# Performance work log

Measured on AMD Instinct MI355X. Metric: run time of the kernel, lower is better.

## Reference

```python
"""Hybrid decoder trunk: DEPTH layers, each with a parallel-branch token mixer and a conv-gated MLP.

Each layer does the following.
  h   = RMSNorm_pre(x)
  One combined projection of h gives q/k/v for differential attention (A), q/k/v for three
  dilated sliding-window head groups (B), and two per-channel sigmoid gates.
  yA  = DiffAttn(h) @ W_A_out ; yB = DilatedMix(h) @ W_B_out
  x   = x + RMSNorm_post( (gA * yA + gB * yB) @ W_mix_out )
  x   = x + RMSNorm_post( ConvGLU(RMSNorm_pre(x)) )
Inputs: x (BATCH, SEQ, D_MODEL) float32; positions (BATCH, SEQ) int32; per-layer parameters stacked on
a leading DEPTH axis.
Output: (BATCH, SEQ, D_MODEL).
"""
import math
import jax, jax.numpy as jnp
from jax import lax
import numpy as np

D_MODEL = 1024
BATCH = 8
SEQ = 4096
DEPTH = 4

A_HEADS = 4
A_QK_DIM = 64
A_V_DIM = 2 * A_QK_DIM
A_WIDTH = A_HEADS * A_V_DIM
B_PAIRS = ((128, 1), (512, 4), (2048, 16))
B_GROUPS = len(B_PAIRS)
B_HEADS = 4
B_HEAD_DIM = 128
B_WIDTH = B_HEADS * B_HEAD_DIM
B_BLOCK = 128
Q_BLOCK = 128
A_Q_COLS = A_HEADS * 2 * A_QK_DIM
A_K_COLS = A_HEADS * 2 * A_QK_DIM
A_V_COLS = A_HEADS * A_V_DIM
B_COLS = B_GROUPS * B_WIDTH
GATE_COLS = 2 * D_MODEL
IN_COLS = A_Q_COLS + A_K_COLS + A_V_COLS + 3 * B_COLS + GATE_COLS
D_FF = 2816
CONV_WIDTH = 3
ROPE_THETA = 10000.0
NORM_EPS = 1e-6


def rms_norm(x, g):
    xf = x.astype(jnp.float32)
    y = xf * lax.rsqrt(jnp.mean(xf * xf, axis=-1, keepdims=True) + NORM_EPS)
    return (y * g.astype(jnp.float32)).astype(x.dtype)


def rope_tables(positions, dim):
    inv = ROPE_THETA ** (-jnp.arange(0, dim, 2, dtype=jnp.float32) / dim)
    ang = positions.astype(jnp.float32)[..., None] * inv
    return jnp.cos(ang)[:, :, None, None, :], jnp.sin(ang)[:, :, None, None, :]


def apply_rope(t, cos, sin):
    tf = t.astype(jnp.float32)
    t1, t2 = jnp.split(tf, 2, axis=-1)
    return jnp.concatenate([t1 * cos - t2 * sin, t2 * cos + t1 * sin], axis=-1).astype(t.dtype)


def diff_attention(q, k, v, lam):
    """q,k: (B,S,H,2,dqk); v: (B,S,H,dv). Causal, (softmax1 - lam*softmax2) @ v, swept in query blocks."""
    b, s, h, _, dqk = q.shape
    nq = s // Q_BLOCK
    scale = dqk ** -0.5
    qb = q.reshape(b, nq, Q_BLOCK, h, 2, dqk).transpose(1, 0, 2, 3, 4, 5)
    kpos = jnp.arange(s)

    def one_block(args):
        qi, i = args
        sc = jnp.einsum('bqhcd,bkhcd->bchqk', qi, k).astype(jnp.float32) * scale
        qpos = i * Q_BLOCK + jnp.arange(Q_BLOCK)
        causal = kpos[None, :] <= qpos[:, None]
        p = jax.nn.softmax(jnp.where(causal, sc, -jnp.inf), axis=-1)
        a = p[:, 0] - lam * p[:, 1]
        return jnp.einsum('bhqk,bkhd->bqhd', a.astype(v.dtype), v)

    o = lax.map(one_block, (qb, jnp.arange(nq)))
    return o.transpose(1, 0, 2, 3, 4).reshape(b, s, h, v.shape[-1])


def dilated_group(q, k, v, window, dil):
    """Causal dilated window attention: query t attends t, t-dil, ..., t-window.
    Keys are gathered by stride via residue classes mod dil; on each subsequence the pattern is a
    band of width window//dil, handled with (previous block, current block) key pairs.
    q,k,v: (B,S,H,D). Returns output (B,S,H,D) and log-sum-exp (B,S,H)."""
    b, s, h, d = q.shape
    L = s // dil
    nwin = window // dil
    nb = -(-L // B_BLOCK)
    Lp = nb * B_BLOCK

    def to_blocks(t):
        t = t.reshape(b, L, dil, h, d).transpose(0, 2, 1, 3, 4)
        t = jnp.pad(t, ((0, 0), (0, 0), (0, Lp - L), (0, 0), (0, 0)))
        return t.reshape(b, dil, nb, B_BLOCK, h, d)

    def with_prev(t):
        prev = jnp.pad(t[:, :, :-1], ((0, 0), (0, 0), (1, 0), (0, 0), (0, 0), (0, 0)))
        return jnp.concatenate([prev, t], axis=3)

    qb, kb, vb = to_blocks(q), to_blocks(k), to_blocks(v)
    kk, vv = with_prev(kb), with_prev(vb)
    sc = jnp.einsum('brnqhd,brnkhd->brnhqk', qb, kk).astype(jnp.float32) * (d ** -0.5)
    qi = jnp.arange(B_BLOCK)[:, None]
    kj = jnp.arange(2 * B_BLOCK)[None, :]
    rel = qi - kj + B_BLOCK
    kabs = jnp.arange(nb)[:, None, None] * B_BLOCK + kj - B_BLOCK
    valid = (rel >= 0) & (rel <= nwin) & (kabs >= 0)
    sc = jnp.where(valid[None, None, :, None], sc, -jnp.inf)
    m = jnp.max(sc, axis=-1, keepdims=True)
    p = jnp.exp(sc - m)
    den = jnp.sum(p, axis=-1, keepdims=True)
    o = jnp.einsum('brnhqk,brnkhd->brnqhd', (p / den).astype(v.dtype), vv)
    lse = (m + jnp.log(den))[..., 0].transpose(0, 1, 2, 4, 3)

    def from_blocks(t):
        t = t.reshape((b, dil, Lp) + t.shape[4:])[:, :, :L]
        t = jnp.moveaxis(t, 1, 2)
        return t.reshape((b, s) + t.shape[3:])

    return from_blocks(o), from_blocks(lse)


def causal_depthwise_conv(u, w, bias):
    """u: (B,S,C); w: (CONV_WIDTH,C), last tap = current position; bias: (C,)."""
    s = u.shape[1]
    up = jnp.pad(u, ((0, 0), (CONV_WIDTH - 1, 0), (0, 0)))
    out = sum(up[:, j:j + s] * w[j] for j in range(CONV_WIDTH))
    return out + bias


def setup_inputs(seed: int = 0) -> dict:
    key = jax.random.key(seed)
    ks = jax.random.split(key, 20)
    f32 = jnp.float32

    def nrm(k, shape, scale):
        return jax.random.normal(k, shape, f32) * scale

    def gain(k, shape):
        return 1.0 + 0.05 * jax.random.normal(k, shape, f32)

    x = jax.random.normal(ks[0], (BATCH, SEQ, D_MODEL), f32)
    offset = jax.random.randint(ks[1], (BATCH, 1), 0, 1024, dtype=jnp.int32)
    positions = (offset + jnp.arange(SEQ, dtype=jnp.int32)[None, :]).astype(jnp.int32)
    return {
        "x": x,
        "positions": positions,
        "pre_mix_g": gain(ks[2], (DEPTH, D_MODEL)),
        "w_in": nrm(ks[3], (DEPTH, D_MODEL, IN_COLS), D_MODEL ** -0.5),
        "diff_lambda": nrm(ks[4], (DEPTH, 4, A_QK_DIM), 0.1),
        "diff_head_g": gain(ks[5], (DEPTH, A_V_DIM)),
        "w_a_out": nrm(ks[6], (DEPTH, A_WIDTH, D_MODEL), A_WIDTH ** -0.5),
        "w_b_out": nrm(ks[7], (DEPTH, B_WIDTH, D_MODEL), B_WIDTH ** -0.5),
        "w_mix_out": nrm(ks[8], (DEPTH, D_MODEL, D_MODEL), D_MODEL ** -0.5),
        "post_mix_g": gain(ks[9], (DEPTH, D_MODEL)),
        "pre_ffn_g": gain(ks[10], (DEPTH, D_MODEL)),
        "w_up": nrm(ks[11], (DEPTH, D_MODEL, 2 * D_FF), D_MODEL ** -0.5),
        "conv_w": nrm(ks[12], (DEPTH, CONV_WIDTH, 2 * D_FF), CONV_WIDTH ** -0.5),
        "conv_b": nrm(ks[13], (DEPTH, 2 * D_FF), 0.01),
        "w_down": nrm(ks[14], (DEPTH, D_FF, D_MODEL), D_FF ** -0.5),
        "post_ffn_g": gain(ks[15], (DEPTH, D_MODEL)),
    }


def reference(x, positions, pre_mix_g, w_in, diff_lambda, diff_head_g, w_a_out, w_b_out,
              w_mix_out, post_mix_g, pre_ffn_g, w_up, conv_w, conv_b, w_down, post_ffn_g):
    b, s, _ = x.shape
    cos_a, sin_a = rope_tables(positions, A_QK_DIM)
    cos_b, sin_b = rope_tables(positions, B_HEAD_DIM)
    split_at = np.cumsum([A_Q_COLS, A_K_COLS, A_V_COLS, B_COLS, B_COLS, B_COLS]).tolist()

    for l in range(DEPTH):
        h = rms_norm(x, pre_mix_g[l])
        proj = h @ w_in[l]
        qa, ka, va, qb, kb, vb, gates = jnp.split(proj, split_at, axis=-1)

        qa = apply_rope(qa.reshape(b, s, A_HEADS, 2, A_QK_DIM), cos_a, sin_a)
        ka = apply_rope(ka.reshape(b, s, A_HEADS, 2, A_QK_DIM), cos_a, sin_a)
        va = va.reshape(b, s, A_HEADS, A_V_DIM)
        lam_init = 0.8 - 0.6 * math.exp(-0.3 * l)
        lv = diff_lambda[l].astype(jnp.float32)
        lam = jnp.exp(jnp.sum(lv[0] * lv[1])) - jnp.exp(jnp.sum(lv[2] * lv[3])) + lam_init
        oa = diff_attention(qa, ka, va, lam)
        oa = rms_norm(oa, diff_head_g[l]) * (1.0 - lam_init)
        ya = oa.reshape(b, s, A_WIDTH) @ w_a_out[l]

        qb = apply_rope(qb.reshape(b, s, B_GROUPS, B_HEADS, B_HEAD_DIM), cos_b, sin_b)
        kb = apply_rope(kb.reshape(b, s, B_GROUPS, B_HEADS, B_HEAD_DIM), cos_b, sin_b)
        vb = vb.reshape(b, s, B_GROUPS, B_HEADS, B_HEAD_DIM)
        outs, lses = [], []
        for g, (window, dil) in enumerate(B_PAIRS):
            o_g, lse_g = dilated_group(qb[:, :, g], kb[:, :, g], vb[:, :, g], window, dil)
            outs.append(o_g)
            lses.append(lse_g)
        wts = jax.nn.softmax(jnp.stack(lses, axis=0), axis=0)
        ob = jnp.einsum('gbsh,gbshd->bshd', wts.astype(x.dtype), jnp.stack(outs, axis=0))
        yb = ob.reshape(b, s, B_WIDTH) @ w_b_out[l]

        g_a, g_b = jnp.split(jax.nn.sigmoid(gates), 2, axis=-1)
        mix = (g_a * ya + g_b * yb) @ w_mix_out[l]
        x = x + rms_norm(mix, post_mix_g[l])

        h = rms_norm(x, pre_ffn_g[l])
        u = causal_depthwise_conv(h @ w_up[l], conv_w[l], conv_b[l])
        gate, val = jnp.split(u, 2, axis=-1)
        y = (jax.nn.gelu(gate, approximate=True) * val) @ w_down[l]
        x = x + rms_norm(y, post_ffn_g[l])
    return x
```

## Files before the change

kernel.hip:

```cpp
#include <hip/hip_runtime.h>
#include <hip/hip_cooperative_groups.h>
#include <cstdio>
#include <cstdint>
namespace cg = cooperative_groups;

#ifndef MK_SINGLE
#define MK_SINGLE 1
#endif

#ifndef MK_REP
#define MK_REP -1
#endif
#ifndef MK_ONLY
#define MK_ONLY -1
#endif
#define PH_EN(k) ((MK_ONLY) < 0 || (MK_ONLY) == (k))
#define LAS __attribute__((address_space(3)))
typedef unsigned short bf16_t;
typedef short bf16x8 __attribute__((ext_vector_type(8)));
typedef short s16x4 __attribute__((ext_vector_type(4)));
typedef float f32x4 __attribute__((ext_vector_type(4)));
typedef float f32x2 __attribute__((ext_vector_type(2)));
typedef unsigned u32x4 __attribute__((ext_vector_type(4)));
typedef unsigned u32x2 __attribute__((ext_vector_type(2)));
typedef __bf16 bf2_t __attribute__((ext_vector_type(2)));

constexpr int DM = 1024, NBATCH = 8, SEQ = 4096, DEPTH = 4, NTOK = NBATCH * SEQ, INC = 8192, DFF = 2816, UPC = 2 * DFF;
constexpr int PLD = INC + 64;
constexpr float EPS = 1e-6f;
constexpr float LOG2E = 1.4426950408889634f;
constexpr int NPH = 10;
constexpr int LDS_MAIN = 131072;
constexpr int LDS_BYTES = LDS_MAIN + 16;

constexpr size_t W_IN = 0, W_A = W_IN + (size_t)INC * DM * 2, W_B = W_A + (size_t)DM * 512 * 2, W_MIX = W_B + (size_t)DM * 512 * 2,
                 W_UP = W_MIX + (size_t)DM * DM * 2, W_DOWN = W_UP + (size_t)UPC * DM * 2, W_END = W_DOWN + (size_t)DM * DFF * 2;
constexpr size_t WS_BAR = (W_END + 255) & ~(size_t)255;
constexpr size_t WS_BAR_BYTES = 16384;
constexpr size_t WS_HB = WS_BAR + WS_BAR_BYTES;
constexpr size_t WS_CH = WS_HB + (size_t)NTOK * DM * 2;
constexpr size_t PER_TOK = 16896 + 2048 + 5120 + 48;

struct Params {
    const float* x_in; const int* pos; const float* pre_mix_g; const float* w_in; const float* diff_lambda; const float* diff_head_g;
    const float* w_a_out; const float* w_b_out; const float* w_mix_out; const float* post_mix_g; const float* pre_ffn_g;
    const float* w_up; const float* conv_w; const float* conv_b; const float* w_down; const float* post_ffn_g;
    float* out; unsigned char* ws;
    int Mc, nchunk, ph_lo, ph_hi;
};

__device__ __forceinline__ unsigned pack2(float a, float b) { f32x2 v = {a, b}; bf2_t r = __builtin_convertvector(v, bf2_t); return __builtin_bit_cast(unsigned, r); }
__device__ __forceinline__ float bflo(unsigned u) { return __uint_as_float(u << 16); }
__device__ __forceinline__ float bfhi(unsigned u) { return __uint_as_float(u & 0xffff0000u); }
__device__ __forceinline__ int opaque_tid() { int t = threadIdx.x; asm volatile("" : "+v"(t)); return t; }
__device__ __forceinline__ int opaque_bid() { int t = blockIdx.x; asm volatile("" : "+s"(t)); return t; }
__device__ __forceinline__ float wave_sum(float v) {
#pragma unroll
    for (int o = 32; o > 0; o >>= 1) v += __shfl_xor(v, o);
    return v;
}

namespace pg8 {
constexpr int BM = 256, BK = 64, HALF = 128, HTB = HALF * BK * 2, STAGE_BYTES = 8 * HTB, NXCD = 8, WGM = 8;
__device__ __forceinline__ int lds_byte(int r, int c) { const int st = (r >> 4) * 2 + (c >> 5), rr = r & 15, cc = c & 31, ob = rr * 64 + cc * 2; return st * 1024 + (ob ^ (((ob >> 9) & 1) << 5)); }
__device__ __forceinline__ void stage_rc(int b, int& R, int& C) { const int st = b / 1024, sb = b % 1024, swz = sb ^ (((sb >> 9) & 1) << 5); R = (st >> 1) * 16 + swz / 64; C = (st & 1) * 32 + (swz % 64) / 2; }
__device__ __forceinline__ int perm32(int rho) { const int n = rho >> 4, i = rho & 15; return 8 * (i >> 2) + 4 * n + (i & 3); }

struct Unit { int pm, pn; };
struct Gemm { const bf16_t* A; const bf16_t* Bt; int M, N, K, lda; };

struct StaticOrder {
    int nM, nN, nwg, G, c;
// ... 74 lines not shown
            PG8_BAR; PG8_WAIT_L(0); PG8_MMA(1, 0, At, B0); PG8_BAR; PG8_SCHED;
            PG8_STAGE(PG8_SB(1, 1), b3 + hstepB, voffB);
            PG8_WAIT_V(6); PG8_BAR; PG8_MMA(1, 1, At, B1); PG8_BAR;
        }
        E(acc, cur, wr, wc, fr, fq);
        if (!has_next) break;
#pragma unroll
        for (int a = 0; a < 2; ++a)
#pragma unroll
            for (int b = 0; b < 2; ++b)
#pragma unroll
                for (int m = 0; m < 4; ++m)
#pragma unroll
                    for (int n = 0; n < 2; ++n) acc[a][b][m][n] = (f32x4){0.f, 0.f, 0.f, 0.f};
        cur = nxt; cA = nA; cB = nB; ++ui;
    }
    PG8_WAIT_V(0);
    if (wr == 0) PG8_BAR;
    PG8_BAR;
#undef PG8_SA
#undef PG8_SB
#undef PG8_STAGE
#undef PG8_LDA
#undef PG8_LDB
#undef PG8_MMA
#undef PG8_WAIT_V
#undef PG8_WAIT_L
#undef PG8_BAR
#undef PG8_SCHED
}

struct EpiProj {
    static constexpr bool PERM = true, ROWPERM = false;
    bf16_t* O; const int* pos;
    __device__ __forceinline__ void operator()(const f32x4 (&acc)[2][2][4][2], const Unit& u, int wr, int wc, int fr, int fq) const {
        const int pn = u.pn;
        int type;
        if (pn < 4) type = 1; else if (pn < 6) type = 0; else if (pn < 18) type = 2; else if (pn < 24) type = 0; else type = 3;
        float inv[2][4];
#pragma unroll
        for (int bj = 0; bj < 2; ++bj)
#pragma unroll
            for (int i = 0; i < 4; ++i) inv[bj][i] = 0.f;
        if (type == 1 || type == 2) {
            const int dim = type == 1 ? 64 : 128;
            const float c1 = (type == 1 ? (2.f / 64.f) : (2.f / 128.f)) * 13.287712379549449f;
#pragma unroll
            for (int bj = 0; bj < 2; ++bj) {
                const int col = pn * 256 + bj * 128 + wc * 32 + 8 * fq; const int jf0 = (col & (dim - 1)) >> 1;
#pragma unroll
                for (int i = 0; i < 4; ++i) inv[bj][i] = __builtin_amdgcn_exp2f(-(float)(jf0 + i) * c1 - 2.651496129472319f);
            }
        }
#pragma unroll
        for (int ai = 0; ai < 2; ++ai)
#pragma unroll
            for (int m = 0; m < 4; ++m) {
                const int row = u.pm * 256 + ai * 128 + wr * 64 + m * 16 + fr;
                const float posf = (float)pos[row];
#pragma unroll
                for (int bj = 0; bj < 2; ++bj) {
                    const int col = pn * 256 + bj * 128 + wc * 32 + 8 * fq;
                    f32x4 v0 = acc[ai][bj][m][0], v1 = acc[ai][bj][m][1];
                    float v[8] = {v0[0], v0[1], v0[2], v0[3], v1[0], v1[1], v1[2], v1[3]};
                    if (type == 1 || type == 2) {
#pragma unroll
                        for (int i = 0; i < 4; ++i) {
                            float rev = posf * inv[bj][i]; rev -= __builtin_rintf(rev);
                            const float sn = __builtin_amdgcn_sinf(rev), cs = __builtin_amdgcn_cosf(rev);
                            const float x1 = v[2 * i], x2 = v[2 * i + 1];
                            v[2 * i] = x1 * cs - x2 * sn; v[2 * i + 1] = x2 * cs + x1 * sn;
                        }
                    } else if (type == 3) {
#pragma unroll
                        for (int i = 0; i < 8; ++i) v[i] = __builtin_amdgcn_rcpf(1.f + __builtin_amdgcn_exp2f(-v[i] * LOG2E));
                    }
                    u32x4 o = {pack2(v[0], v[1]), pack2(v[2], v[3]), pack2(v[4], v[5]), pack2(v[6], v[7])};
                    *(u32x4*)(O + (size_t)row * PLD + col) = o;
                }
            }
    }
};
struct EpiBf16 {
    static constexpr bool PERM = true, ROWPERM = false;
    bf16_t* O; int ldc;
    __device__ __forceinline__ void operator()(const f32x4 (&acc)[2][2][4][2], const Unit& u, int wr, int wc, int fr, int fq) const {
#pragma unroll
        for (int ai = 0; ai < 2; ++ai)
#pragma unroll
            for (int m = 0; m < 4; ++m) {
                const int row = u.pm * 256 + ai * 128 + wr * 64 + m * 16 + fr;
#pragma unroll
                for (int bj = 0; bj < 2; ++bj) {
                    const int col = u.pn * 256 + bj * 128 + wc * 32 + 8 * fq;
                    f32x4 v0 = acc[ai][bj][m][0], v1 = acc[ai][bj][m][1];
                    u32x4 o = {pack2(v0[0], v0[1]), pack2(v0[2], v0[3]), pack2(v1[0], v1[1]), pack2(v1[2], v1[3])};
                    *(u32x4*)(O + (size_t)row * ldc + col) = o;
// ... 21 lines not shown
                    if (MODE == 1) { const u32x4 zo = *zp;
                        r[0] += bflo(zo[0]); r[1] += bfhi(zo[0]); r[2] += bflo(zo[1]); r[3] += bfhi(zo[1]);
                        r[4] += bflo(zo[2]); r[5] += bfhi(zo[2]); r[6] += bflo(zo[3]); r[7] += bfhi(zo[3]); }
                    u32x4 o = {pack2(r[0], r[1]), pack2(r[2], r[3]), pack2(r[4], r[5]), pack2(r[6], r[7])};
                    *zp = o;
                }
            }
    }
};
struct EpiF32 {
    static constexpr bool PERM = false, ROWPERM = false;
    float* C; int ldc;
    __device__ __forceinline__ void operator()(const f32x4 (&acc)[2][2][4][2], const Unit& u, int wr, int wc, int fr, int fq) const {
#pragma unroll
        for (int ai = 0; ai < 2; ++ai)
#pragma unroll
            for (int m = 0; m < 4; ++m) {
                float* rowp = C + (size_t)(u.pm * 256 + ai * 128 + wr * 64 + m * 16 + fr) * ldc + u.pn * 256 + wc * 32 + 4 * fq;
#pragma unroll
                for (int bj = 0; bj < 2; ++bj)
#pragma unroll
                    for (int n = 0; n < 2; ++n) *(f32x4*)(rowp + bj * 128 + n * 16) = acc[ai][bj][m][n];
            }
    }
};

__device__ __forceinline__ float gelu_tanh_e(float x) {
    const float t = 0.7978845608028654f * (x + 0.044715f * x * x * x);
    return x * __builtin_amdgcn_rcpf(1.f + __builtin_amdgcn_exp2f(-2.f * LOG2E * t));
}
__device__ __forceinline__ float dpp_shr1(float v) { return __builtin_bit_cast(float, __builtin_amdgcn_update_dpp(0, __builtin_bit_cast(int, v), 0x111, 0xf, 0xf, true)); }
struct EpiConvGlu {
    static constexpr bool PERM = true, ROWPERM = true;
    bf16_t* Aout; bf16_t* edge; const float* cw; const float* cb;
    __device__ __forceinline__ void operator()(const f32x4 (&acc)[2][2][4][2], const Unit& u, int wr, int wc, int fr, int fq) const {
#pragma unroll
        for (int bj = 0; bj < 2; ++bj) {
            const int col = u.pn * 256 + bj * 128 + wc * 32 + 8 * fq;
            const int ch = col >> 1;
            f32x4 wg[3], wv[3];
#pragma unroll
            for (int t = 0; t < 3; ++t) { wg[t] = *(const f32x4*)(cw + t * UPC + ch); wv[t] = *(const f32x4*)(cw + t * UPC + DFF + ch); }
            const f32x4 bg = *(const f32x4*)(cb + ch), bv = *(const f32x4*)(cb + DFF + ch);
#pragma unroll
            for (int ai = 0; ai < 2; ++ai) {
                const int tok0 = u.pm * 256 + ai * 128 + wr * 64;
                f32x4 G[4], V[4];
#pragma unroll
                for (int m = 0; m < 4; ++m) { const f32x4 a0 = acc[ai][bj][m][0], a1 = acc[ai][bj][m][1];
                    G[m] = (f32x4){a0[0], a0[2], a1[0], a1[2]}; V[m] = (f32x4){a0[1], a0[3], a1[1], a1[3]}; }
                f32x4 Gp3, Gp2, Vp3, Vp2;
#pragma unroll
                for (int k = 0; k < 4; ++k) { Gp3[k] = dpp_shr1(G[3][k]); Gp2[k] = dpp_shr1(G[2][k]); Vp3[k] = dpp_shr1(V[3][k]); Vp2[k] = dpp_shr1(V[2][k]); }
                bf16_t* eb = edge + (size_t)(tok0 >> 6) * 4 * UPC + col;
                if (fr == 0) {
#pragma unroll
                    for (int m = 0; m < 2; ++m) { u32x4 o = {pack2(G[m][0], V[m][0]), pack2(G[m][1], V[m][1]), pack2(G[m][2], V[m][2]), pack2(G[m][3], V[m][3])}; *(u32x4*)(eb + (size_t)m * UPC) = o; }
                }
                if (fr == 15) {
#pragma unroll
                    for (int m = 2; m < 4; ++m) { u32x4 o = {pack2(G[m][0], V[m][0]), pack2(G[m][1], V[m][1]), pack2(G[m][2], V[m][2]), pack2(G[m][3], V[m][3])}; *(u32x4*)(eb + (size_t)m * UPC) = o; }
                }
#pragma unroll
                for (int m = 0; m < 4; ++m) {
                    const f32x4 g1 = (m >= 1) ? G[m >= 1 ? m - 1 : 0] : Gp3, g2 = (m >= 2) ? G[m >= 2 ? m - 2 : 0] : (m == 1 ? Gp3 : Gp2);
                    const f32x4 v1 = (m >= 1) ? V[m >= 1 ? m - 1 : 0] : Vp3, v2 = (m >= 2) ? V[m >= 2 ? m - 2 : 0] : (m == 1 ? Vp3 : Vp2);
                    const f32x4 cg_ = wg[0] * g2 + wg[1] * g1 + wg[2] * G[m] + bg;
                    const f32x4 cv_ = wv[0] * v2 + wv[1] * v1 + wv[2] * V[m] + bv;
                    u32x2 o = {pack2(gelu_tanh_e(cg_[0]) * cv_[0], gelu_tanh_e(cg_[1]) * cv_[1]), pack2(gelu_tanh_e(cg_[2]) * cv_[2], gelu_tanh_e(cg_[3]) * cv_[3])};
                    *(u32x2*)(Aout + (size_t)(tok0 + 4 * fr + m) * DFF + ch) = o;
                }
            }
        }
    }
};
}

__device__ __forceinline__ void convert_matrix(const float* __restrict__ src, bf16_t* __restrict__ dst, int K, int N, int kind, const float* __restrict__ rowg, float rowmul,
                                               int tile0, int ntiles_total_before, int& item, int stride, LAS float* tile) {
    const int nTk = K / 64, nT = (N / 64) * nTk;
    const int tid = opaque_tid();
    while (item < ntiles_total_before + nT) {
// ... 8 lines not shown
#pragma unroll
            for (int i = 0; i < 8; ++i) { const int kl = kl0 + 8 * i, k = tk * 64 + kl;
                float v = src[(size_t)k * N + no] * cs;
                if (rowg) v *= rowg[(kind == 1) ? (k & 127) : k] * rowmul;
                tile[kl * 65 + nl] = v; }
        }
        __syncthreads();
        {
            const int kl = tid & 63, nl0 = tid >> 6;
#pragma unroll
            for (int i = 0; i < 8; ++i) { const int nl = nl0 + 8 * i;
                const unsigned pk = pack2(tile[kl * 65 + nl], 0.f);
                dst[(size_t)(tn * 64 + nl) * K + tk * 64 + kl] = (bf16_t)(pk & 0xffffu); }
        }
        __syncthreads();
        item += stride;
    }
    (void)tile0;
}

__device__ void convert_weights(const Params& p, int l, LAS unsigned char* lds) {
    LAS float* tile = (LAS float*)lds;
    unsigned char* ws = p.ws;
    int item = opaque_bid(); const int stride = gridDim.x; int before = 0;
    const float lam_init = 0.8f - 0.6f * __expf(-0.3f * (float)l);
    convert_matrix(p.w_in + (size_t)l * DM * INC, (bf16_t*)(ws + W_IN), DM, INC, 0, p.pre_mix_g + l * DM, 1.f, 0, before, item, stride, tile); before += (INC / 64) * (DM / 64);
    convert_matrix(p.w_a_out + (size_t)l * 512 * DM, (bf16_t*)(ws + W_A), 512, DM, 1, p.diff_head_g + l * 128, 1.f - lam_init, 0, before, item, stride, tile); before += (DM / 64) * (512 / 64);
    convert_matrix(p.w_b_out + (size_t)l * 512 * DM, (bf16_t*)(ws + W_B), 512, DM, 2, nullptr, 1.f, 0, before, item, stride, tile); before += (DM / 64) * (512 / 64);
    convert_matrix(p.w_mix_out + (size_t)l * DM * DM, (bf16_t*)(ws + W_MIX), DM, DM, 2, nullptr, 1.f, 0, before, item, stride, tile); before += (DM / 64) * (DM / 64);
    convert_matrix(p.w_up + (size_t)l * DM * UPC, (bf16_t*)(ws + W_UP), DM, UPC, 4, p.pre_ffn_g + l * DM, 1.f, 0, before, item, stride, tile); before += (UPC / 64) * (DM / 64);
    convert_matrix(p.w_down + (size_t)l * DFF * DM, (bf16_t*)(ws + W_DOWN), DFF, DM, 2, nullptr, 1.f, 0, before, item, stride, tile);
}

__device__ void rowpass(const float* __restrict__ xsrc, const bf16_t* __restrict__ add, const float* __restrict__ g, float* __restrict__ xdst, bf16_t* __restrict__ hb, int rows) {
    const int tid = opaque_tid(); const int lane = tid & 63, wv = tid >> 6;
    constexpr int NR = 2;
    const int rstride = gridDim.x * 8;
    for (int r0 = opaque_bid() * 8 + wv; r0 < rows; r0 += rstride * NR) {
        f32x4 xv[NR][4]; u32x2 avr[NR][4];
#pragma unroll
        for (int q = 0; q < NR; ++q) { const int r = r0 + q * rstride;
            if (r < rows) {
#pragma unroll
                for (int i = 0; i < 4; ++i) xv[q][i] = *(const f32x4*)(xsrc + (size_t)r * DM + i * 256 + lane * 4);
                if (add) {
#pragma unroll
                    for (int i = 0; i < 4; ++i) avr[q][i] = *(const u32x2*)(add + (size_t)r * DM + i * 256 + lane * 4);
                }
            } }
#pragma unroll
        for (int q = 0; q < NR; ++q) { const int r = r0 + q * rstride;
            if (r < rows) {
                if (add) {
                    f32x4 av[1][4];
#pragma unroll
                    for (int i = 0; i < 4; ++i) av[0][i] = (f32x4){bflo(avr[q][i][0]), bfhi(avr[q][i][0]), bflo(avr[q][i][1]), bfhi(avr[q][i][1])};
                    float ss = 0.f;
#pragma unroll
                    for (int i = 0; i < 4; ++i) ss += av[0][i][0] * av[0][i][0] + av[0][i][1] * av[0][i][1] + av[0][i][2] * av[0][i][2] + av[0][i][3] * av[0][i][3];
                    ss = wave_sum(ss);
                    const float rs = __builtin_amdgcn_rsqf(ss * (1.f / DM) + EPS);
#pragma unroll
                    for (int i = 0; i < 4; ++i) { const f32x4 gv = *(const f32x4*)(g + i * 256 + lane * 4);
                        xv[q][i] = xv[q][i] + av[0][i] * gv * rs;
                        *(f32x4*)(xdst + (size_t)r * DM + i * 256 + lane * 4) = xv[q][i]; }
                }
                if (hb) {
                    float ss = 0.f;
#pragma unroll
                    for (int i = 0; i < 4; ++i) ss += xv[q][i][0] * xv[q][i][0] + xv[q][i][1] * xv[q][i][1] + xv[q][i][2] * xv[q][i][2] + xv[q][i][3] * xv[q][i][3];
                    ss = wave_sum(ss);
                    const float rs = __builtin_amdgcn_rsqf(ss * (1.f / DM) + EPS);
#pragma unroll
                    for (int i = 0; i < 4; ++i) { u32x2 o = {pack2(xv[q][i][0] * rs, xv[q][i][1] * rs), pack2(xv[q][i][2] * rs, xv[q][i][3] * rs)};
                        *(u32x2*)(hb + (size_t)r * DM + i * 256 + lane * 4) = o; }
                }
            } }
    }
}

struct AttnJob {
    const bf16_t* Q; const bf16_t* K; const bf16_t* V;
    int t0, dil, n, jt0, jt1, W;
    bf16_t* O; int ldo; float* lse; float lam;
};
constexpr int KSTR = 272, VSTR = 288, KBYTES = 64 * KSTR, VBYTES = 64 * VSTR, ABUF = KBYTES + VBYTES;

template <int NC>
__device__ __forceinline__ void attn_job(const AttnJob& J, LAS unsigned char* lds) {
    const int tid = opaque_tid(), lane = tid & 63, w = __builtin_amdgcn_readfirstlane(tid >> 6), li = lane & 15, g = lane >> 4;
    const int qidx = J.n * 128 + w * 16 + li;
    const size_t qtok = (size_t)J.t0 + (size_t)J.dil * qidx;
    bf16x8 qf[4];
    { const bf16_t* qp = J.Q + qtok * PLD + 8 * g;
#pragma unroll
      for (int f = 0; f < 4; ++f) qf[f] = *(const bf16x8*)(qp + f * 32); }
    f32x4 oacc[NC][8], lacc[NC];
#pragma unroll
    for (int c = 0; c < NC; ++c) { lacc[c] = (f32x4){0.f, 0.f, 0.f, 0.f};
#pragma unroll
        for (int d = 0; d < 8; ++d) oacc[c][d] = (f32x4){0.f, 0.f, 0.f, 0.f}; }
    float mref[NC];
#pragma unroll
    for (int c = 0; c < NC; ++c) mref[c] = 0.f;
    bool first = true;
    const bf16x8 ones = {16256, 16256, 16256, 16256, 16256, 16256, 16256, 16256};

    const int srow = tid >> 4, sch = tid & 15;
    u32x4 kst[2], vst[2];
    auto gload = [&](int j) {
#pragma unroll
        for (int i = 0; i < 2; ++i) { const size_t tok = (size_t)J.t0 + (size_t)J.dil * (64 * j + srow + 32 * i);
            kst[i] = *(const u32x4*)(J.K + tok * PLD + sch * 8); vst[i] = *(const u32x4*)(J.V + tok * PLD + sch * 8); }
    };
    auto lstore = [&](int b) {
#pragma unroll
        for (int i = 0; i < 2; ++i) { *(LAS u32x4*)(lds + b * ABUF + (srow + 32 * i) * KSTR + sch * 16) = kst[i];
            *(LAS u32x4*)(lds + b * ABUF + KBYTES + (srow + 32 * i) * VSTR + sch * 16) = vst[i]; }
    };
    const int ntile = J.jt1 - J.jt0;
    gload(J.jt1 - 1); lstore(0);
    __syncthreads();
    const int qlo = J.n * 128 + w * 16, qhi = qlo + 15;
    for (int jj = 0; jj < ntile; ++jj) {
        const int j = J.jt1 - 1 - jj;
        const int cb = jj & 1;
        const bool more = (jj + 1 < ntile);
        if (more) gload(j - 1);
        const int relmax = qhi - 64 * j, relmin = qlo - (64 * j + 63);
        if (relmax >= 0 && relmin <= J.W) {
            const bool needmask = (relmin < 0) || (relmax > J.W);
            LAS unsigned char* kb_ = lds + cb * ABUF; LAS unsigned char* vb_ = kb_ + KBYTES;
            f32x4 sacc[NC][4];
#pragma unroll
            for (int c = 0; c < NC; ++c)
#pragma unroll
                for (int kb = 0; kb < 4; ++kb) sacc[c][kb] = (f32x4){-mref[c], -mref[c], -mref[c], -mref[c]};
#pragma unroll
            for (int kb = 0; kb < 4; ++kb)
#pragma unroll
                for (int f = 0; f < 4; ++f) {
                    const bf16x8 kf = *(const LAS bf16x8*)(kb_ + (kb * 16 + li) * KSTR + (f * 32 + 8 * g) * 2);
                    const int c = (NC == 2) ? (f >> 1) : 0;
                    sacc[c][kb] = __builtin_amdgcn_mfma_f32_16x16x32_bf16(kf, qf[f], sacc[c][kb], 0, 0, 0);
                }
            if (needmask) {
                asm volatile("" ::: "memory");
#pragma unroll
                for (int kb = 0; kb < 4; ++kb)
#pragma unroll
                    for (int r = 0; r < 4; ++r) { const int rel = qidx - (64 * j + 16 * kb + 4 * g + r);
                        if (rel < 0 || rel > J.W) {
#pragma unroll
                            for (int c = 0; c < NC; ++c) sacc[c][kb][r] = -INFINITY; } }
            }
            bf16x8 pf[NC][2];
#pragma unroll
            for (int c = 0; c < NC; ++c) {
                float tm = fmaxf(fmaxf(sacc[c][0][0], sacc[c][0][1]), fmaxf(sacc[c][0][2], sacc[c][0][3]));
#pragma unroll
                for (int kb = 1; kb < 4; ++kb) tm = fmaxf(fmaxf(tm, sacc[c][kb][0]), fmaxf(fmaxf(sacc[c][kb][1], sacc[c][kb][2]), sacc[c][kb][3]));
                if (first || __any(tm > 8.f)) {
                    asm volatile("" ::: "memory");
                    tm = fmaxf(tm, __shfl_xor(tm, 16)); tm = fmaxf(tm, __shfl_xor(tm, 32));
                    const float delta = first ? tm : fmaxf(tm, 0.f);
                    const float alpha = first ? 1.f : __builtin_amdgcn_exp2f(-delta);
                    mref[c] += delta;
#pragma unroll
                    for (int kb = 0; kb < 4; ++kb) sacc[c][kb] = sacc[c][kb] - delta;
#pragma unroll
                    for (int d = 0; d < 8; ++d) oacc[c][d] = oacc[c][d] * alpha;
                    lacc[c] = lacc[c] * alpha;
                }
                float pv[4][4];
#pragma unroll
                for (int kb = 0; kb < 4; ++kb)
#pragma unroll
                    for (int r = 0; r < 4; ++r) pv[kb][r] = __builtin_amdgcn_exp2f(sacc[c][kb][r]);
#pragma unroll
                for (int kk = 0; kk < 2; ++kk) {
                    u32x4 pk = {pack2(pv[2 * kk][0], pv[2 * kk][1]), pack2(pv[2 * kk][2], pv[2 * kk][3]),
                                pack2(pv[2 * kk + 1][0], pv[2 * kk + 1][1]), pack2(pv[2 * kk + 1][2], pv[2 * kk + 1][3])};
                    pf[c][kk] = __builtin_bit_cast(bf16x8, pk);
                }
            }
            first = false;
#pragma unroll
            for (int kk = 0; kk < 2; ++kk) {
#pragma unroll
                for (int c = 0; c < NC; ++c) lacc[c] = __builtin_amdgcn_mfma_f32_16x16x32_bf16(ones, pf[c][kk], lacc[c], 0, 0, 0);
#pragma unroll
                for (int d = 0; d < 8; ++d) {
                    LAS unsigned char* vp = vb_ + (kk * 32 + 4 * g + (li >> 2)) * VSTR + (li & 3) * 8 + d * 32;
                    const s16x4 lo = __builtin_amdgcn_ds_read_tr16_b64_v4i16((LAS s16x4*)vp);
                    const s16x4 hi = __builtin_amdgcn_ds_read_tr16_b64_v4i16((LAS s16x4*)(vp + 16 * VSTR));
                    const bf16x8 vf = {lo[0], lo[1], lo[2], lo[3], hi[0], hi[1], hi[2], hi[3]};
#pragma unroll
                    for (int c = 0; c < NC; ++c) oacc[c][d] = __builtin_amdgcn_mfma_f32_16x16x32_bf16(vf, pf[c][kk], oacc[c][d], 0, 0, 0);
                }
            }
        }
        if (more) lstore(cb ^ 1);
        __syncthreads();
    }
    float linv[NC], lsum[NC];
#pragma unroll
    for (int c = 0; c < NC; ++c) { lsum[c] = lacc[c][0]; linv[c] = 1.f / lsum[c]; }
    bf16_t* op = J.O + qtok * J.ldo + 4 * g;
    if (NC == 2) {
        float ss = 0.f;
#pragma unroll
        for (int d = 0; d < 8; ++d)
#pragma unroll
            for (int r = 0; r < 4; ++r) { const float v = oacc[0][d][r] * linv[0] - J.lam * oacc[NC - 1][d][r] * linv[NC - 1]; oacc[0][d][r] = v; ss += v * v; }
        ss += __shfl_xor(ss, 16); ss += __shfl_xor(ss, 32);
        const float rs = __builtin_amdgcn_rsqf(ss * (1.f / 128.f) + EPS);
#pragma unroll
        for (int d = 0; d < 8; ++d) { u32x2 o = {pack2(oacc[0][d][0] * rs, oacc[0][d][1] * rs), pack2(oacc[0][d][2] * rs, oacc[0][d][3] * rs)};
            *(u32x2*)(op + 16 * d) = o; }
    } else {
#pragma unroll
        for (int d = 0; d < 8; ++d) { u32x2 o = {pack2(oacc[0][d][0] * linv[0], oacc[0][d][1] * linv[0]), pack2(oacc[0][d][2] * linv[0], oacc[0][d][3] * linv[0])};
            *(u32x2*)(op + 16 * d) = o; }
        if (g == 0) J.lse[qtok * 4] = mref[0] + __builtin_amdgcn_logf(lsum[0]);
    }
}

__device__ void attn_phase(const Params& p, int l, const bf16_t* proj, bf16_t* oab, bf16_t* og, float* lse, LAS unsigned char* lds) {
    const int nbl = p.Mc / SEQ;
    const int nA = nbl * 4 * 16, nB = nbl * 384;
    float lam;
    { const int lane = opaque_tid() & 63; const float* lv = p.diff_lambda + l * 256;
      const float s1 = wave_sum(lv[lane] * lv[64 + lane]), s2 = wave_sum(lv[128 + lane] * lv[192 + lane]);
// ... 102 lines not shown
    nloc = mine > 0u ? mine : 1u; nx = cnt > 0u ? cnt : 1u;
}
__device__ __forceinline__ void xcd_barrier(const XcdBarrier& b) {
    asm volatile("s_waitcnt vmcnt(0)" ::: "memory");
    __syncthreads();
    if (threadIdx.x == 0) {
        unsigned* bar = b.bar;
        __builtin_amdgcn_s_waitcnt(0);
        unsigned nloc = b.st[0], nx = b.st[1];
        if (nloc == 0u) { xcd_barrier_complete(bar, b.x, nloc, nx); b.st[0] = nloc; b.st[1] = nx; }
        const unsigned old = xb_add(&bar[XB_XSUB(b.x)], 1u);
        const unsigned gen = old / nloc;
        if (old + 1u == (gen + 1u) * nloc) {
            __builtin_amdgcn_fence(__ATOMIC_RELEASE, "agent");
            asm volatile("s_waitcnt vmcnt(0)" ::: "memory");
            const unsigned og = xb_add(&bar[XB_TOP], 1u);
            const unsigned tg = og / nx;
            if (og + 1u == (tg + 1u) * nx) xb_add(&bar[XB_TOPGEN], 1u);
            else XB_SPIN(xb_ld(&bar[XB_TOPGEN]) == tg, bar);
            __builtin_amdgcn_fence(__ATOMIC_ACQUIRE, "agent");
            xb_add(&bar[XB_XGEN(b.x)], 1u);
            asm volatile("s_waitcnt vmcnt(0)" ::: "memory");
        } else {
            XB_SPIN(xb_ld(&bar[XB_XGEN(b.x)]) == gen, bar);
            __builtin_amdgcn_fence(__ATOMIC_ACQUIRE, "agent");
            asm volatile("s_waitcnt vmcnt(0)" ::: "memory");
        }
    }
    __syncthreads();
}

__device__ __forceinline__ void run_step(const Params& p, int step, LAS unsigned char* lds) {
    unsigned char* ws = p.ws;
    bf16_t* HB = (bf16_t*)(ws + WS_HB);
    const size_t Mc = p.Mc;
    unsigned char* R1 = ws + WS_CH; unsigned char* R2 = R1 + Mc * 16896; unsigned char* R3 = R2 + Mc * 2048; float* LSE = (float*)(R3 + Mc * 5120);
    bf16_t* proj = (bf16_t*)R1; bf16_t* abuf = (bf16_t*)R1; bf16_t* edge = (bf16_t*)(R1 + Mc * 5632);
    bf16_t* zbuf = (bf16_t*)R2; bf16_t* hb2 = (bf16_t*)R2;
    bf16_t* oab = (bf16_t*)R3; bf16_t* og = (bf16_t*)(R3 + Mc * 2048); bf16_t* mix = (bf16_t*)R3;
    if (step == 0) {
        if (!PH_EN(100)) return;
        rowpass(p.x_in, nullptr, nullptr, nullptr, HB, NTOK);
        convert_weights(p, 0, lds);
        return;
    }
    const int s1 = step - 1; const int ph = s1 % NPH; const int lc = s1 / NPH; const int c = lc % p.nchunk, l = lc / p.nchunk;
    const size_t row0 = (size_t)c * Mc;
    pg8::StaticOrder S;
    switch (ph) {
    case 0: if (PH_EN(0)) { pg8::Gemm g{HB + row0 * DM, (const bf16_t*)(ws + W_IN), (int)Mc, INC, DM, DM}; S.init((int)Mc, INC, gridDim.x, opaque_bid());
              pg8::EpiProj E{proj, p.pos + row0}; pg8::gemm_phase(lds, g, S, E); } break;
    case 1: if (PH_EN(1)) attn_phase(p, l, proj, oab, og, LSE, lds); break;
    case 2: if (PH_EN(2)) { pg8::Gemm g{oab, (const bf16_t*)(ws + W_A), (int)Mc, DM, 512, DM}; S.init((int)Mc, DM, gridDim.x, opaque_bid());
              pg8::EpiGate<0> E{zbuf, proj, 6144}; pg8::gemm_phase(lds, g, S, E); combine_phase(p, og, LSE, oab); } break;
    case 3: if (PH_EN(3)) { pg8::Gemm g{oab + 512, (const bf16_t*)(ws + W_B), (int)Mc, DM, 512, DM}; S.init((int)Mc, DM, gridDim.x, opaque_bid());
              pg8::EpiGate<1> E{zbuf, proj, 7168}; pg8::gemm_phase(lds, g, S, E); } break;
    case 4: if (PH_EN(4)) { pg8::Gemm g{zbuf, (const bf16_t*)(ws + W_MIX), (int)Mc, DM, DM, DM}; S.init((int)Mc, DM, gridDim.x, opaque_bid());
              pg8::EpiBf16 E{mix, DM}; pg8::gemm_phase(lds, g, S, E); } break;
    case 5: if (PH_EN(5)) rowpass((l == 0 ? p.x_in : p.out) + row0 * DM, mix, p.post_mix_g + l * DM, p.out + row0 * DM, hb2, (int)Mc); break;
    case 6: if (PH_EN(6)) { pg8::Gemm g{hb2, (const bf16_t*)(ws + W_UP), (int)Mc, UPC, DM, DM}; S.init((int)Mc, UPC, gridDim.x, opaque_bid());
              pg8::EpiConvGlu E{abuf, edge, p.conv_w + (size_t)l * 3 * UPC, p.conv_b + (size_t)l * UPC}; pg8::gemm_phase(lds, g, S, E); } break;
    case 7: if (PH_EN(7)) convfix_phase(p, l, edge, abuf); break;
    case 8: if (PH_EN(8)) { pg8::Gemm g{abuf, (const bf16_t*)(ws + W_DOWN), (int)Mc, DM, DFF, DFF}; S.init((int)Mc, DM, gridDim.x, opaque_bid());
              pg8::EpiBf16 E{mix, DM}; pg8::gemm_phase(lds, g, S, E); } break;
    case 9: if (PH_EN(9)) { rowpass(p.out + row0 * DM, mix, p.post_ffn_g + l * DM, p.out + row0 * DM, (l + 1 < DEPTH) ? HB + row0 * DM : nullptr, (int)Mc);
             if (c == p.nchunk - 1 && l + 1 < DEPTH) { convert_weights(p, l + 1, lds); if (MK_REP == 101) convert_weights(p, l + 1, lds); } }
             break;
    }
}

template <bool COOP>
__global__ void __launch_bounds__(512, 2) mk_fwd(Params p) {
    extern __shared__ __attribute__((aligned(16))) unsigned char smem[];
    LAS unsigned char* lds = (LAS unsigned char*)smem;
    XcdBarrier bar;
    if (COOP) {
        volatile LAS unsigned* st = (volatile LAS unsigned*)(lds + LDS_MAIN);
        if (threadIdx.x == 0) { st[0] = 0u; st[1] = 0u; }
        __syncthreads();
        bar = xcd_barrier_post((unsigned*)(p.ws + WS_BAR), st);
    }
    for (int step = p.ph_lo; step < p.ph_hi; ++step) {
        run_step(p, step, lds);
        if (MK_REP >= 0 && step > 0 && (step - 1) % NPH == MK_REP) { __syncthreads(); run_step(p, step, lds); }
        if (MK_REP == 100 && step == 0) { __syncthreads(); run_step(p, step, lds); }
        if (COOP && step + 1 < p.ph_hi) {
            if (step == p.ph_lo) cg::this_grid().sync();
            else xcd_barrier(bar);
        }
    }
}

extern "C" void kernel_launch(void* const* d_in, const int* in_sizes, int n_in, void* d_out, int out_size, void* d_ws, size_t ws_size, hipStream_t stream) {
    static int grid = 0; static int Mc = 0;
    if (grid == 0) {
        int dev = 0, cus = 0, per_cu = 0;
        hipGetDevice(&dev);
        hipDeviceGetAttribute(&cus, hipDeviceAttributeMultiprocessorCount, dev);
// ... 31 lines not shown
```

Baseline: 8.884 ms.

## Keep residual stream in bf16 with deferred RMSNorm scale and reschedule attention LDS reads

The residual stream x is now kept in bf16 (HB) rather than fp32 in the output buffer. The per-row RMSNorm reciprocal scale goes into a small side buffer and is applied in the projection and up-GEMM epilogues, so the normalized bf16 copy and the fp32 round-trips through memory are no longer written. Separately, the attention inner loop now batches K and V fragment LDS reads ahead of the MFMA chains, fenced by sched_barriers, to overlap loads with matrix math. Keeping the residual in bf16 across layers loses precision, and the extra register-held fragments add register pressure.

```diff
diff --git a/kernel.hip b/kernel.hip
--- a/kernel.hip
+++ b/kernel.hip
@@ -37,7 +37,8 @@
                  W_UP = W_MIX + (size_t)DM * DM * 2, W_DOWN = W_UP + (size_t)UPC * DM * 2, W_END = W_DOWN + (size_t)DM * DFF * 2;
 constexpr size_t WS_BAR = (W_END + 255) & ~(size_t)255;
 constexpr size_t WS_BAR_BYTES = 16384;
-constexpr size_t WS_HB = WS_BAR + WS_BAR_BYTES;
+constexpr size_t WS_RS = WS_BAR + WS_BAR_BYTES;
+constexpr size_t WS_HB = WS_RS + (size_t)NTOK * 4;
 constexpr size_t WS_CH = WS_HB + (size_t)NTOK * DM * 2;
 constexpr size_t PER_TOK = 16896 + 2048 + 5120 + 48;
 
@@ -178,7 +179,7 @@
 
 struct EpiProj {
     static constexpr bool PERM = true, ROWPERM = false;
-    bf16_t* O; const int* pos;
+    bf16_t* O; const int* pos; const float* rs;
     __device__ __forceinline__ void operator()(const f32x4 (&acc)[2][2][4][2], const Unit& u, int wr, int wc, int fr, int fq) const {
         const int pn = u.pn;
         int type;
@@ -203,12 +204,12 @@
 #pragma unroll
             for (int m = 0; m < 4; ++m) {
                 const int row = u.pm * 256 + ai * 128 + wr * 64 + m * 16 + fr;
-                const float posf = (float)pos[row];
+                const float posf = (float)pos[row]; const float rsc = rs[row];
 #pragma unroll
                 for (int bj = 0; bj < 2; ++bj) {
                     const int col = pn * 256 + bj * 128 + wc * 32 + 8 * fq;
                     f32x4 v0 = acc[ai][bj][m][0], v1 = acc[ai][bj][m][1];
-                    float v[8] = {v0[0], v0[1], v0[2], v0[3], v1[0], v1[1], v1[2], v1[3]};
+                    float v[8] = {v0[0] * rsc, v0[1] * rsc, v0[2] * rsc, v0[3] * rsc, v1[0] * rsc, v1[1] * rsc, v1[2] * rsc, v1[3] * rsc};
                     if (type == 1 || type == 2) {
 #pragma unroll
                         for (int i = 0; i < 4; ++i) {
@@ -296,7 +297,7 @@
 __device__ __forceinline__ float dpp_shr1(float v) { return __builtin_bit_cast(float, __builtin_amdgcn_update_dpp(0, __builtin_bit_cast(int, v), 0x111, 0xf, 0xf, true)); }
 struct EpiConvGlu {
     static constexpr bool PERM = true, ROWPERM = true;
-    bf16_t* Aout; bf16_t* edge; const float* cw; const float* cb;
+    bf16_t* Aout; bf16_t* edge; const float* cw; const float* cb; const float* rs;
     __device__ __forceinline__ void operator()(const f32x4 (&acc)[2][2][4][2], const Unit& u, int wr, int wc, int fr, int fq) const {
 #pragma unroll
         for (int bj = 0; bj < 2; ++bj) {
@@ -311,7 +312,7 @@
                 const int tok0 = u.pm * 256 + ai * 128 + wr * 64;
                 f32x4 G[4], V[4];
 #pragma unroll
-                for (int m = 0; m < 4; ++m) { const f32x4 a0 = acc[ai][bj][m][0], a1 = acc[ai][bj][m][1];
+                for (int m = 0; m < 4; ++m) { const float rsc = rs[tok0 + 4 * fr + m]; const f32x4 a0 = acc[ai][bj][m][0] * rsc, a1 = acc[ai][bj][m][1] * rsc;
                     G[m] = (f32x4){a0[0], a0[2], a1[0], a1[2]}; V[m] = (f32x4){a0[1], a0[3], a1[1], a1[3]}; }
                 f32x4 Gp3, Gp2, Vp3, Vp2;
 #pragma unroll
@@ -386,7 +387,7 @@
     convert_matrix(p.w_down + (size_t)l * DFF * DM, (bf16_t*)(ws + W_DOWN), DFF, DM, 2, nullptr, 1.f, 0, before, item, stride, tile);
 }
 
-__device__ void rowpass(const float* __restrict__ xsrc, const bf16_t* __restrict__ add, const float* __restrict__ g, float* __restrict__ xdst, bf16_t* __restrict__ hb, int rows) {
+__device__ void rowpass(const float* __restrict__ xsrc32, bf16_t* __restrict__ x16, const bf16_t* __restrict__ add, const float* __restrict__ g, float* __restrict__ out32, float* __restrict__ rs_out, int rows) {
     const int tid = opaque_tid(); const int lane = tid & 63, wv = tid >> 6;
     constexpr int NR = 2;
     const int rstride = gridDim.x * 8;
@@ -395,8 +396,13 @@
 #pragma unroll
         for (int q = 0; q < NR; ++q) { const int r = r0 + q * rstride;
             if (r < rows) {
-#pragma unroll
-                for (int i = 0; i < 4; ++i) xv[q][i] = *(const f32x4*)(xsrc + (size_t)r * DM + i * 256 + lane * 4);
+                if (xsrc32) {
+#pragma unroll
+                    for (int i = 0; i < 4; ++i) xv[q][i] = *(const f32x4*)(xsrc32 + (size_t)r * DM + i * 256 + lane * 4);
+                } else {
+#pragma unroll
+                    for (int i = 0; i < 4; ++i) { const u32x2 t = *(const u32x2*)(x16 + (size_t)r * DM + i * 256 + lane * 4); xv[q][i] = (f32x4){bflo(t[0]), bfhi(t[0]), bflo(t[1]), bfhi(t[1])}; }
+                }
                 if (add) {
 #pragma unroll
                     for (int i = 0; i < 4; ++i) avr[q][i] = *(const u32x2*)(add + (size_t)r * DM + i * 256 + lane * 4);
@@ -406,28 +412,29 @@
         for (int q = 0; q < NR; ++q) { const int r = r0 + q * rstride;
             if (r < rows) {
                 if (add) {
-                    f32x4 av[1][4];
-#pragma unroll
-                    for (int i = 0; i < 4; ++i) av[0][i] = (f32x4){bflo(avr[q][i][0]), bfhi(avr[q][i][0]), bflo(avr[q][i][1]), bfhi(avr[q][i][1])};
+                    f32x4 av[4];
+#pragma unroll
+                    for (int i = 0; i < 4; ++i) av[i] = (f32x4){bflo(avr[q][i][0]), bfhi(avr[q][i][0]), bflo(avr[q][i][1]), bfhi(avr[q][i][1])};
                     float ss = 0.f;
 #pragma unroll
-                    for (int i = 0; i < 4; ++i) ss += av[0][i][0] * av[0][i][0] + av[0][i][1] * av[0][i][1] + av[0][i][2] * av[0][i][2] + av[0][i][3] * av[0][i][3];
+                    for (int i = 0; i < 4; ++i) ss += av[i][0] * av[i][0] + av[i][1] * av[i][1] + av[i][2] * av[i][2] + av[i][3] * av[i][3];
                     ss = wave_sum(ss);
                     const float rs = __builtin_amdgcn_rsqf(ss * (1.f / DM) + EPS);
 #pragma unroll
-                    for (int i = 0; i < 4; ++i) { const f32x4 gv = *(const f32x4*)(g + i * 256 + lane * 4);
-                        xv[q][i] = xv[q][i] + av[0][i] * gv * rs;
-                        *(f32x4*)(xdst + (size_t)r * DM + i * 256 + lane * 4) = xv[q][i]; }
-                }
-                if (hb) {
+                    for (int i = 0; i < 4; ++i) { const f32x4 gv = *(const f32x4*)(g + i * 256 + lane * 4); xv[q][i] = xv[q][i] + av[i] * gv * rs; }
+                }
+                if (out32) {
+#pragma unroll
+                    for (int i = 0; i < 4; ++i) *(f32x4*)(out32 + (size_t)r * DM + i * 256 + lane * 4) = xv[q][i];
+                } else {
                     float ss = 0.f;
 #pragma unroll
                     for (int i = 0; i < 4; ++i) ss += xv[q][i][0] * xv[q][i][0] + xv[q][i][1] * xv[q][i][1] + xv[q][i][2] * xv[q][i][2] + xv[q][i][3] * xv[q][i][3];
                     ss = wave_sum(ss);
-                    const float rs = __builtin_amdgcn_rsqf(ss * (1.f / DM) + EPS);
-#pragma unroll
-                    for (int i = 0; i < 4; ++i) { u32x2 o = {pack2(xv[q][i][0] * rs, xv[q][i][1] * rs), pack2(xv[q][i][2] * rs, xv[q][i][3] * rs)};
-                        *(u32x2*)(hb + (size_t)r * DM + i * 256 + lane * 4) = o; }
+                    if (lane == 0) rs_out[r] = __builtin_amdgcn_rsqf(ss * (1.f / DM) + EPS);
+#pragma unroll
+                    for (int i = 0; i < 4; ++i) { u32x2 o = {pack2(xv[q][i][0], xv[q][i][1]), pack2(xv[q][i][2], xv[q][i][3])};
+                        *(u32x2*)(x16 + (size_t)r * DM + i * 256 + lane * 4) = o; }
                 }
             } }
     }
@@ -490,14 +497,29 @@
             for (int c = 0; c < NC; ++c)
 #pragma unroll
                 for (int kb = 0; kb < 4; ++kb) sacc[c][kb] = (f32x4){-mref[c], -mref[c], -mref[c], -mref[c]};
-#pragma unroll
-            for (int kb = 0; kb < 4; ++kb)
-#pragma unroll
-                for (int f = 0; f < 4; ++f) {
-                    const bf16x8 kf = *(const LAS bf16x8*)(kb_ + (kb * 16 + li) * KSTR + (f * 32 + 8 * g) * 2);
-                    const int c = (NC == 2) ? (f >> 1) : 0;
-                    sacc[c][kb] = __builtin_amdgcn_mfma_f32_16x16x32_bf16(kf, qf[f], sacc[c][kb], 0, 0, 0);
-                }
+            {
+                bf16x8 kf[4][4];
+#pragma unroll
+                for (int f = 0; f < 4; ++f)
+#pragma unroll
+                    for (int kb = 0; kb < 4; ++kb) kf[f][kb] = *(const LAS bf16x8*)(kb_ + (kb * 16 + li) * KSTR + (f * 32 + 8 * g) * 2);
+                __builtin_amdgcn_sched_barrier(0);
+#pragma unroll
+                for (int f = 0; f < 4; ++f)
+#pragma unroll
+                    for (int kb = 0; kb < 4; ++kb) { const int c = (NC == 2) ? (f >> 1) : 0;
+                        sacc[c][kb] = __builtin_amdgcn_mfma_f32_16x16x32_bf16(kf[f][kb], qf[f], sacc[c][kb], 0, 0, 0); }
+                __builtin_amdgcn_sched_barrier(0);
+            }
+            bf16x8 vf0[8], vf1[8];
+#pragma unroll
+            for (int d = 0; d < 8; ++d) {
+                LAS unsigned char* vp = vb_ + (4 * g + (li >> 2)) * VSTR + (li & 3) * 8 + d * 32;
+                const s16x4 lo = __builtin_amdgcn_ds_read_tr16_b64_v4i16((LAS s16x4*)vp);
+                const s16x4 hi = __builtin_amdgcn_ds_read_tr16_b64_v4i16((LAS s16x4*)(vp + 16 * VSTR));
+                vf0[d] = (bf16x8){lo[0], lo[1], lo[2], lo[3], hi[0], hi[1], hi[2], hi[3]};
+            }
+            __builtin_amdgcn_sched_barrier(0);
             if (needmask) {
                 asm volatile("" ::: "memory");
 #pragma unroll
@@ -539,20 +561,28 @@
                 }
             }
             first = false;
-#pragma unroll
-            for (int kk = 0; kk < 2; ++kk) {
-#pragma unroll
-                for (int c = 0; c < NC; ++c) lacc[c] = __builtin_amdgcn_mfma_f32_16x16x32_bf16(ones, pf[c][kk], lacc[c], 0, 0, 0);
-#pragma unroll
-                for (int d = 0; d < 8; ++d) {
-                    LAS unsigned char* vp = vb_ + (kk * 32 + 4 * g + (li >> 2)) * VSTR + (li & 3) * 8 + d * 32;
-                    const s16x4 lo = __builtin_amdgcn_ds_read_tr16_b64_v4i16((LAS s16x4*)vp);
-                    const s16x4 hi = __builtin_amdgcn_ds_read_tr16_b64_v4i16((LAS s16x4*)(vp + 16 * VSTR));
-                    const bf16x8 vf = {lo[0], lo[1], lo[2], lo[3], hi[0], hi[1], hi[2], hi[3]};
-#pragma unroll
-                    for (int c = 0; c < NC; ++c) oacc[c][d] = __builtin_amdgcn_mfma_f32_16x16x32_bf16(vf, pf[c][kk], oacc[c][d], 0, 0, 0);
-                }
-            }
+            __builtin_amdgcn_sched_barrier(0);
+#pragma unroll
+            for (int d = 0; d < 8; ++d) {
+                LAS unsigned char* vp = vb_ + (32 + 4 * g + (li >> 2)) * VSTR + (li & 3) * 8 + d * 32;
+                const s16x4 lo = __builtin_amdgcn_ds_read_tr16_b64_v4i16((LAS s16x4*)vp);
+                const s16x4 hi = __builtin_amdgcn_ds_read_tr16_b64_v4i16((LAS s16x4*)(vp + 16 * VSTR));
+                vf1[d] = (bf16x8){lo[0], lo[1], lo[2], lo[3], hi[0], hi[1], hi[2], hi[3]};
+            }
+            __builtin_amdgcn_sched_barrier(0);
+#pragma unroll
+            for (int c = 0; c < NC; ++c) lacc[c] = __builtin_amdgcn_mfma_f32_16x16x32_bf16(ones, pf[c][0], lacc[c], 0, 0, 0);
+#pragma unroll
+            for (int d = 0; d < 8; ++d)
+#pragma unroll
+                for (int c = 0; c < NC; ++c) oacc[c][d] = __builtin_amdgcn_mfma_f32_16x16x32_bf16(vf0[d], pf[c][0], oacc[c][d], 0, 0, 0);
+            __builtin_amdgcn_sched_barrier(0);
+#pragma unroll
+            for (int c = 0; c < NC; ++c) lacc[c] = __builtin_amdgcn_mfma_f32_16x16x32_bf16(ones, pf[c][1], lacc[c], 0, 0, 0);
+#pragma unroll
+            for (int d = 0; d < 8; ++d)
+#pragma unroll
+                for (int c = 0; c < NC; ++c) oacc[c][d] = __builtin_amdgcn_mfma_f32_16x16x32_bf16(vf1[d], pf[c][1], oacc[c][d], 0, 0, 0);
         }
         if (more) lstore(cb ^ 1);
         __syncthreads();
@@ -721,7 +751,7 @@
 
 __device__ __forceinline__ void run_step(const Params& p, int step, LAS unsigned char* lds) {
     unsigned char* ws = p.ws;
-    bf16_t* HB = (bf16_t*)(ws + WS_HB);
+    bf16_t* HB = (bf16_t*)(ws + WS_HB); float* RS = (float*)(ws + WS_RS);
     const size_t Mc = p.Mc;
     unsigned char* R1 = ws + WS_CH; unsigned char* R2 = R1 + Mc * 16896; unsigned char* R3 = R2 + Mc * 2048; float* LSE = (float*)(R3 + Mc * 5120);
     bf16_t* proj = (bf16_t*)R1; bf16_t* abuf = (bf16_t*)R1; bf16_t* edge = (bf16_t*)(R1 + Mc * 5632);
@@ -729,7 +759,7 @@
     bf16_t* oab = (bf16_t*)R3; bf16_t* og = (bf16_t*)(R3 + Mc * 2048); bf16_t* mix = (bf16_t*)R3;
     if (step == 0) {
         if (!PH_EN(100)) return;
-        rowpass(p.x_in, nullptr, nullptr, nullptr, HB, NTOK);
+        rowpass(p.x_in, HB, nullptr, nullptr, nullptr, RS, NTOK);
         convert_weights(p, 0, lds);
         return;
     }
@@ -738,7 +768,7 @@
     pg8::StaticOrder S;
     switch (ph) {
     case 0: if (PH_EN(0)) { pg8::Gemm g{HB + row0 * DM, (const bf16_t*)(ws + W_IN), (int)Mc, INC, DM, DM}; S.init((int)Mc, INC, gridDim.x, opaque_bid());
-              pg8::EpiProj E{proj, p.pos + row0}; pg8::gemm_phase(lds, g, S, E); } break;
+              pg8::EpiProj E{proj, p.pos + row0, RS + row0}; pg8::gemm_phase(lds, g, S, E); } break;
     case 1: if (PH_EN(1)) attn_phase(p, l, proj, oab, og, LSE, lds); break;
     case 2: if (PH_EN(2)) { pg8::Gemm g{oab, (const bf16_t*)(ws + W_A), (int)Mc, DM, 512, DM}; S.init((int)Mc, DM, gridDim.x, opaque_bid());
               pg8::EpiGate<0> E{zbuf, proj, 6144}; pg8::gemm_phase(lds, g, S, E); combine_phase(p, og, LSE, oab); } break;
@@ -746,13 +776,13 @@
               pg8::EpiGate<1> E{zbuf, proj, 7168}; pg8::gemm_phase(lds, g, S, E); } break;
     case 4: if (PH_EN(4)) { pg8::Gemm g{zbuf, (const bf16_t*)(ws + W_MIX), (int)Mc, DM, DM, DM}; S.init((int)Mc, DM, gridDim.x, opaque_bid());
               pg8::EpiBf16 E{mix, DM}; pg8::gemm_phase(lds, g, S, E); } break;
-    case 5: if (PH_EN(5)) rowpass((l == 0 ? p.x_in : p.out) + row0 * DM, mix, p.post_mix_g + l * DM, p.out + row0 * DM, hb2, (int)Mc); break;
-    case 6: if (PH_EN(6)) { pg8::Gemm g{hb2, (const bf16_t*)(ws + W_UP), (int)Mc, UPC, DM, DM}; S.init((int)Mc, UPC, gridDim.x, opaque_bid());
-              pg8::EpiConvGlu E{abuf, edge, p.conv_w + (size_t)l * 3 * UPC, p.conv_b + (size_t)l * UPC}; pg8::gemm_phase(lds, g, S, E); } break;
+    case 5: if (PH_EN(5)) rowpass(nullptr, HB + row0 * DM, mix, p.post_mix_g + l * DM, nullptr, RS + row0, (int)Mc); break;
+    case 6: if (PH_EN(6)) { pg8::Gemm g{HB + row0 * DM, (const bf16_t*)(ws + W_UP), (int)Mc, UPC, DM, DM}; S.init((int)Mc, UPC, gridDim.x, opaque_bid());
+              pg8::EpiConvGlu E{abuf, edge, p.conv_w + (size_t)l * 3 * UPC, p.conv_b + (size_t)l * UPC, RS + row0}; pg8::gemm_phase(lds, g, S, E); } break;
     case 7: if (PH_EN(7)) convfix_phase(p, l, edge, abuf); break;
     case 8: if (PH_EN(8)) { pg8::Gemm g{abuf, (const bf16_t*)(ws + W_DOWN), (int)Mc, DM, DFF, DFF}; S.init((int)Mc, DM, gridDim.x, opaque_bid());
               pg8::EpiBf16 E{mix, DM}; pg8::gemm_phase(lds, g, S, E); } break;
-    case 9: if (PH_EN(9)) { rowpass(p.out + row0 * DM, mix, p.post_ffn_g + l * DM, p.out + row0 * DM, (l + 1 < DEPTH) ? HB + row0 * DM : nullptr, (int)Mc);
+    case 9: if (PH_EN(9)) { rowpass(nullptr, HB + row0 * DM, mix, p.post_ffn_g + l * DM, (l + 1 < DEPTH) ? nullptr : p.out + row0 * DM, RS + row0, (int)Mc);
              if (c == p.nchunk - 1 && l + 1 < DEPTH) { convert_weights(p, l + 1, lds); if (MK_REP == 101) convert_weights(p, l + 1, lds); } }
              break;
     }
```

New measurement: 8.655 ms. 1.03x faster.
